# Performance work log

Measured on AMD Instinct MI355X. Metric: run time of the kernel, lower is better.

## Reference

```python
"""Hybrid diffusion / flow-matching backbone over latent tokens with a context prefix.

Inputs:  x (BATCH, SEQ, D_MODEL) noisy latent tokens on a grid of width GRID_W,
         c (BATCH, D_MODEL) per-sample conditioning vector,
         ctx (BATCH, CTX_LEN, D_MODEL) context tokens (un-noised prefix),
         c_ctx (D_MODEL,) learned constant modulation vector for context tokens,
         plus per-layer weights (stacked over layers of the same kind).
Output:  latent stream (BATCH, SEQ, D_MODEL) after DEPTH layers.

Layer i uses token mixer (i mod 2): 0 = 2-D neighbourhood attention with relative
position bias, 1 = sliding-window grouped-query attention with sink logits and 2-D
axial rotary. Each token mixer is followed by a squared-ReLU MLP. All sub-layers are
pre-RMSNorm + adaLN (shift, scale, gate). Latent queries attend in one softmax to
their local latent keys plus all context keys; context queries read context only.
"""
import jax, jax.numpy as jnp
from jax import lax

D_MODEL = 1024
BATCH = 4
SEQ = 8192
DEPTH = 2

GRID_W = 64
CTX_LEN = 256
N_MIXERS = 2
N_HEADS = 16
HEAD_DIM = D_MODEL // N_HEADS
NA_KH = 8
NA_KW = 16
SWA_KV_HEADS = 4
SWA_GROUP = N_HEADS // SWA_KV_HEADS
SWA_WINDOW = 128
SWA_BLOCK = 128
D_FF = 4 * D_MODEL
ROPE_BASE = 10000.0
NORM_EPS = 1e-6
NEG_INF = -1e30
N_NA_LAYERS = (DEPTH + 1) // 2
N_SWA_LAYERS = DEPTH // 2


def rms_norm(x, g):
    xf = x.astype(jnp.float32)
    y = xf * lax.rsqrt(jnp.mean(xf * xf, axis=-1, keepdims=True) + NORM_EPS)
    return (y * g.astype(jnp.float32)).astype(x.dtype)


def modulate(h, shift, scale):
    return h * (1 + scale) + shift


def squared_relu_mlp(h, w1, w2):
    return jnp.square(jax.nn.relu(h @ w1)) @ w2


def axial_rope_tables(L):
    t = jnp.arange(L, dtype=jnp.int32)
    row = (t // GRID_W).astype(jnp.float32)
    col = (t % GRID_W).astype(jnp.float32)
    n_freq = HEAD_DIM // 4
    inv = ROPE_BASE ** (-jnp.arange(n_freq, dtype=jnp.float32) / n_freq)
    ang = jnp.stack([row[:, None] * inv, col[:, None] * inv], axis=1)
    return jnp.cos(ang), jnp.sin(ang)


def apply_axial_rope(x, cos, sin):
    B, L, h, dh = x.shape
    xr = x.astype(jnp.float32).reshape(B, L, h, 2, 2, dh // 4)
    x1, x2 = xr[..., 0, :], xr[..., 1, :]
    cb = cos[None, :, None]
    sb = sin[None, :, None]
    out = jnp.stack([x1 * cb - x2 * sb, x1 * sb + x2 * cb], axis=-2)
    return out.reshape(B, L, h, dh).astype(x.dtype)


def context_attention(q, k, v, sink=None):
    B, C, KV, G, dh = q.shape
    s = jnp.einsum('bqkgd,bskd->bkgqs', q, k, preferred_element_type=jnp.float32) * (dh ** -0.5)
    if sink is not None:
        s_sink = jnp.broadcast_to(sink.reshape(1, KV, G, 1, 1).astype(jnp.float32), (B, KV, G, C, 1))
        s = jnp.concatenate([s, s_sink], axis=-1)
    p = jax.nn.softmax(s, axis=-1)[..., :C].astype(v.dtype)
    o = jnp.einsum('bkgqs,bskd->bqkgd', p, v)
    return o.reshape(B, C, KV * G * dh)


def neighborhood_attention(q, k, v, kc, vc, rpb):
    B, L, H, dh = q.shape
    rows = L // GRID_W
    kh = min(NA_KH, rows)
    kw = min(NA_KW, GRID_W)
    n_loc = kh * kw
    scale = dh ** -0.5
    qg = q.reshape(B, rows, GRID_W, H, dh)
    kg = k.reshape(B, rows, GRID_W, H, dh)
    vg = v.reshape(B, rows, GRID_W, H, dh)
    cols = jnp.arange(GRID_W)
    col_start = jnp.clip(cols - kw // 2, 0, GRID_W - kw)
    col_idx = col_start[:, None] + jnp.arange(kw)[None, :]
    col_off = col_idx - cols[:, None] + (NA_KW - 1)

    def one_row(r):
        r0 = jnp.clip(r - kh // 2, 0, rows - kh)
        k_rows = lax.dynamic_slice_in_dim(kg, r0, kh, axis=1)
        v_rows = lax.dynamic_slice_in_dim(vg, r0, kh, axis=1)
        k_win = k_rows[:, :, col_idx]
        v_win = v_rows[:, :, col_idx]
        q_row = lax.dynamic_index_in_dim(qg, r, axis=1, keepdims=False)
        s_loc = jnp.einsum('bqhd,bkqwhd->bhqkw', q_row, k_win,
                           preferred_element_type=jnp.float32) * scale
        row_off = r0 + jnp.arange(kh) - r + (NA_KH - 1)
        bias = rpb[:, row_off[:, None, None], col_off[None, :, :]]
        s_loc = s_loc + jnp.transpose(bias, (0, 2, 1, 3)).astype(jnp.float32)[None]
        s_ctx = jnp.einsum('bqhd,bchd->bhqc', q_row, kc,
                           preferred_element_type=jnp.float32) * scale
        s = jnp.concatenate([s_loc.reshape(B, H, GRID_W, n_loc), s_ctx], axis=-1)
        p = jax.nn.softmax(s, axis=-1).astype(v.dtype)
        p_loc = p[..., :n_loc].reshape(B, H, GRID_W, kh, kw)
        p_ctx = p[..., n_loc:]
        return (jnp.einsum('bhqkw,bkqwhd->bqhd', p_loc, v_win)
                + jnp.einsum('bhqc,bchd->bqhd', p_ctx, vc))

    out = lax.map(one_row, jnp.arange(rows))
    return jnp.transpose(out, (1, 0, 2, 3, 4)).reshape(B, L, H * dh)


def sliding_window_attention(q, k, v, kc, vc, sink):
    B, L, KV, G, dh = q.shape
    C = kc.shape[1]
    T = SWA_BLOCK
    nb = L // T
    scale = dh ** -0.5
    qb = q.reshape(B, nb, T, KV, G, dh)
    pad = jnp.zeros((B, T, KV, dh), k.dtype)
    kp = jnp.concatenate([pad, k, pad], axis=1)
    vp = jnp.concatenate([pad, v, pad], axis=1)
    rel = (jnp.arange(3 * T)[None, :] - T) - jnp.arange(T)[:, None]
    s_sink = jnp.broadcast_to(sink.reshape(1, KV, G, 1, 1).astype(jnp.float32), (B, KV, G, T, 1))

    def one_block(j):
        q_blk = lax.dynamic_index_in_dim(qb, j, axis=1, keepdims=False)
        k_blk = lax.dynamic_slice_in_dim(kp, j * T, 3 * T, axis=1)
        v_blk = lax.dynamic_slice_in_dim(vp, j * T, 3 * T, axis=1)
        kpos = (j - 1) * T + jnp.arange(3 * T)
        valid = (jnp.abs(rel) <= SWA_WINDOW) & ((kpos >= 0) & (kpos < L))[None, :]
        s_loc = jnp.einsum('bqkgd,bskd->bkgqs', q_blk, k_blk,
                           preferred_element_type=jnp.float32) * scale
        s_loc = jnp.where(valid, s_loc, NEG_INF)
        s_ctx = jnp.einsum('bqkgd,bckd->bkgqc', q_blk, kc,
                           preferred_element_type=jnp.float32) * scale
        s = jnp.concatenate([s_loc, s_ctx, s_sink], axis=-1)
        p = jax.nn.softmax(s, axis=-1).astype(v.dtype)
        return (jnp.einsum('bkgqs,bskd->bqkgd', p[..., :3 * T], v_blk)
                + jnp.einsum('bkgqc,bckd->bqkgd', p[..., 3 * T:3 * T + C], vc))

    out = lax.map(one_block, jnp.arange(nb))
    return jnp.transpose(out, (1, 0, 2, 3, 4, 5)).reshape(B, L, KV * G * dh)


def setup_inputs(seed: int = 0) -> dict:
    key = jax.random.key(seed)
    ks = jax.random.split(key, 24)
    f = jnp.float32
    d = D_MODEL
    kv_w = SWA_KV_HEADS * HEAD_DIM

    def nrm(k, shape, scale):
        return jax.random.normal(k, shape, f) * scale

    return {
        "x": nrm(ks[0], (BATCH, SEQ, d), 1.0),
        "c": nrm(ks[1], (BATCH, d), 1.0),
        "ctx": nrm(ks[2], (BATCH, CTX_LEN, d), 1.0),
        "c_ctx": nrm(ks[3], (d,), 1.0),
        "ada_w": nrm(ks[4], (DEPTH, d, 6 * d), 0.5 * d ** -0.5),
        "ada_b": nrm(ks[5], (DEPTH, 6 * d), 0.02),
        "g_mix": 1.0 + nrm(ks[6], (DEPTH, d), 0.02),
        "g_mlp": 1.0 + nrm(ks[7], (DEPTH, d), 0.02),
        "mlp_w1": nrm(ks[8], (DEPTH, d, D_FF), d ** -0.5),
        "mlp_w2": nrm(ks[9], (DEPTH, D_FF, d), D_FF ** -0.5),
        "na_wqkv": nrm(ks[10], (N_NA_LAYERS, d, 3 * d), d ** -0.5),
        "na_q_gain": 1.0 + nrm(ks[11], (N_NA_LAYERS, HEAD_DIM), 0.02),
        "na_k_gain": 1.0 + nrm(ks[12], (N_NA_LAYERS, HEAD_DIM), 0.02),
        "na_rpb": nrm(ks[13], (N_NA_LAYERS, N_HEADS, 2 * NA_KH - 1, 2 * NA_KW - 1), 0.1),
        "na_wo": nrm(ks[14], (N_NA_LAYERS, d, d), d ** -0.5),
        "swa_wqkv": nrm(ks[15], (N_SWA_LAYERS, d, d + 2 * kv_w), d ** -0.5),
        "swa_q_gain": 1.0 + nrm(ks[16], (N_SWA_LAYERS, HEAD_DIM), 0.02),
        "swa_k_gain": 1.0 + nrm(ks[17], (N_SWA_LAYERS, HEAD_DIM), 0.02),
        "swa_sink": nrm(ks[18], (N_SWA_LAYERS, N_HEADS), 0.5),
        "swa_wo": nrm(ks[19], (N_SWA_LAYERS, d, d), d ** -0.5),
    }


def reference(x, c, ctx, c_ctx, ada_w, ada_b, g_mix, g_mlp, mlp_w1, mlp_w2,
              na_wqkv, na_q_gain, na_k_gain, na_rpb, na_wo,
              swa_wqkv, swa_q_gain, swa_k_gain, swa_sink, swa_wo):
    B, L, D = x.shape
    C = ctx.shape[1]
    H, dh, KV, G = N_HEADS, HEAD_DIM, SWA_KV_HEADS, SWA_GROUP
    cos, sin = axial_rope_tables(L)
    silu_c = jax.nn.silu(c)
    silu_cc = jax.nn.silu(c_ctx)
    h_lat = x
    h_ctx = ctx
    for i in range(DEPTH):
        last = i == DEPTH - 1
        j = i // N_MIXERS
        mod_lat = (silu_c @ ada_w[i] + ada_b[i])[:, None, :]
        mod_ctx = (silu_cc @ ada_w[i] + ada_b[i])[None, None, :]
        sh1, sc1, ga1, sh2, sc2, ga2 = jnp.split(mod_lat, 6, axis=-1)
        csh1, csc1, cga1, csh2, csc2, cga2 = jnp.split(mod_ctx, 6, axis=-1)
        u_lat = modulate(rms_norm(h_lat, g_mix[i]), sh1, sc1)
        u_ctx = modulate(rms_norm(h_ctx, g_mix[i]), csh1, csc1)

        if i % N_MIXERS == 0:
            w = na_wqkv[j]
            ql, kl, vl = jnp.split((u_lat @ w).reshape(B, L, 3, H, dh), 3, axis=2)
            qc, kc, vc = jnp.split((u_ctx @ w).reshape(B, C, 3, H, dh), 3, axis=2)
            ql, kl, vl = ql[:, :, 0], kl[:, :, 0], vl[:, :, 0]
            qc, kc, vc = qc[:, :, 0], kc[:, :, 0], vc[:, :, 0]
            ql, qc = rms_norm(ql, na_q_gain[j]), rms_norm(qc, na_q_gain[j])
            kl, kc = rms_norm(kl, na_k_gain[j]), rms_norm(kc, na_k_gain[j])
            y_lat = neighborhood_attention(ql, kl, vl, kc, vc, na_rpb[j]) @ na_wo[j]
            if not last:
                y_ctx = context_attention(qc[:, :, :, None, :], kc, vc) @ na_wo[j]
        else:
            w = swa_wqkv[j]
            pl = u_lat @ w
            pc = u_ctx @ w
            kvw = KV * dh
            ql = pl[..., :D].reshape(B, L, H, dh)
            kl = pl[..., D:D + kvw].reshape(B, L, KV, dh)
            vl = pl[..., D + kvw:].reshape(B, L, KV, dh)
            qc = pc[..., :D].reshape(B, C, H, dh)
            kc = pc[..., D:D + kvw].reshape(B, C, KV, dh)
            vc = pc[..., D + kvw:].reshape(B, C, KV, dh)
            ql, qc = rms_norm(ql, swa_q_gain[j]), rms_norm(qc, swa_q_gain[j])
            kl, kc = rms_norm(kl, swa_k_gain[j]), rms_norm(kc, swa_k_gain[j])
            ql = apply_axial_rope(ql, cos, sin)
            kl = apply_axial_rope(kl, cos, sin)
            y_lat = sliding_window_attention(ql.reshape(B, L, KV, G, dh), kl, vl,
                                             kc, vc, swa_sink[j]) @ swa_wo[j]
            if not last:
                y_ctx = context_attention(qc.reshape(B, C, KV, G, dh), kc, vc,
                                          sink=swa_sink[j]) @ swa_wo[j]

        h_lat = h_lat + ga1 * y_lat
        h_lat = h_lat + ga2 * squared_relu_mlp(
            modulate(rms_norm(h_lat, g_mlp[i]), sh2, sc2), mlp_w1[i], mlp_w2[i])
        if not last:
            h_ctx = h_ctx + cga1 * y_ctx
            h_ctx = h_ctx + cga2 * squared_relu_mlp(
                modulate(rms_norm(h_ctx, g_mlp[i]), csh2, csc2), mlp_w1[i], mlp_w2[i])
    return h_lat
```

## Files before the change

kernel.hip:

```cpp
#include <hip/hip_runtime.h>
#include <hip/hip_cooperative_groups.h>
#include <cstdio>
#include <cstdint>
namespace cg = cooperative_groups;
namespace pg8 {
#define PG8_LAS __attribute__((address_space(3)))
typedef unsigned short bf16_t;
typedef short bf16x8 __attribute__((ext_vector_type(8)));
typedef float f32x4 __attribute__((ext_vector_type(4)));
typedef unsigned u32x4 __attribute__((ext_vector_type(4)));
constexpr int BM = 256, BK = 64, HALF = 128, HTB = HALF * BK * 2  , STAGE_BYTES = 8 * HTB, NXCD = 8, WGM = 8;

__host__ __device__ __forceinline__ int lds_byte(int r, int c) { const int st = (r >> 4) * 2 + (c >> 5), rr = r & 15, cc = c & 31, ob = rr * 64 + cc * 2; return st * 1024 + (ob ^ (((ob >> 9) & 1) << 5)); }
__host__ __device__ __forceinline__ void stage_rc(int b, int& R, int& C) { const int st = b / 1024, sb = b % 1024, swz = sb ^ (((sb >> 9) & 1) << 5); R = (st >> 1) * 16 + swz / 64; C = (st & 1) * 32 + (swz % 64) / 2; }
__host__ __device__ __forceinline__ int perm32(int rho) { const int n = rho >> 4, i = rho & 15; return 8 * (i >> 2) + 4 * n + (i & 3); }

struct Unit { int pm, pn, k0, nt; };
struct Gemm { const bf16_t* A; const bf16_t* Bt; int M, N, K; };

struct StaticOrder {
    int nM, nN, nwg, G, c;
    __host__ __device__ void init(int M, int N, int G_, int c_) { nM = M / BM; nN = N / BM; nwg = nM * nN; G = G_; c = c_; }
    __host__ __device__ bool next(int i, Unit& u) const {
        const long L = (long)i * G + c; if (L >= nwg) return false;
// ... 144 lines not shown
constexpr size_t WS_GAINS = 1 * MiB + 768 * 1024;
constexpr size_t WS_BND = 1 * MiB + 896 * 1024;
constexpr size_t WS_BAR = 64 * 1024;
constexpr size_t WS_ARGS = 0;
constexpr size_t WS_WQKV0 = 2 * MiB, WS_WO0 = 8 * MiB, WS_WQKV1 = 10 * MiB, WS_WO1 = 13 * MiB, WS_W1 = 16 * MiB, WS_W2 = 32 * MiB;
constexpr size_t WS_HC = 48 * MiB;
constexpr size_t WS_U = 52 * MiB;
constexpr size_t WS_Q = 118 * MiB, WS_K = 184 * MiB, WS_V = 250 * MiB, WS_O = 316 * MiB;
constexpr size_t WS_HMID = 118 * MiB;
constexpr size_t WS_PART = 382 * MiB;
constexpr size_t WS_HB = 446 * MiB;
constexpr size_t WS_END = 510 * MiB;

typedef pg8::f32x4 f32x4;
typedef pg8::bf16x8 bf16x8;
typedef unsigned short bf16_t;
typedef unsigned u32x4 __attribute__((ext_vector_type(4)));
typedef unsigned u32x2 __attribute__((ext_vector_type(2)));
typedef float f32x2_t __attribute__((ext_vector_type(2)));
typedef __bf16 bf16x2_t __attribute__((ext_vector_type(2)));
typedef short s16x4 __attribute__((ext_vector_type(4)));
__device__ __forceinline__ unsigned pkbf(float lo, float hi) { f32x2_t v = {lo, hi}; bf16x2_t b = __builtin_convertvector(v, bf16x2_t); return __builtin_bit_cast(unsigned, b); }

template <int CTRL> __device__ __forceinline__ float dppf(float v) { return __uint_as_float((unsigned)__builtin_amdgcn_update_dpp(0, (int)__float_as_uint(v), CTRL, 0xF, 0xF, true)); }
__device__ __forceinline__ float xsum4(float v) {
    auto a = __builtin_amdgcn_permlane16_swap(__float_as_uint(v), __float_as_uint(v), false, false);
    v = __uint_as_float(a[0]) + __uint_as_float(a[1]);
    auto b = __builtin_amdgcn_permlane32_swap(__float_as_uint(v), __float_as_uint(v), false, false);
    return __uint_as_float(b[0]) + __uint_as_float(b[1]);
}
__device__ __forceinline__ float wave_sum64(float v) {
    v += dppf<0xB1>(v); v += dppf<0x4E>(v); v += dppf<0x141>(v); v += dppf<0x140>(v);
    return xsum4(v);
}

struct EpiRelu2 {
    static constexpr bool PERM = true, AFTER_DRAIN = false;
    bf16_t* O; int ldc;
    __device__ __forceinline__ void operator()(const f32x4 (&acc)[2][2][4][2], const pg8::Unit& u, int wr, int wc, int fr, int fq) const {
        const int row0 = u.pm * 256 + wr * 64 + fr, col0 = u.pn * 256 + wc * 32 + 8 * fq;
#pragma unroll
        for (int ai = 0; ai < 2; ++ai)
#pragma unroll
            for (int m = 0; m < 4; ++m) { bf16_t* rowp = O + (size_t)(row0 + ai * 128 + m * 16) * ldc + col0;
#pragma unroll
                for (int bj = 0; bj < 2; ++bj) { f32x4 v0 = acc[ai][bj][m][0], v1 = acc[ai][bj][m][1];
#pragma unroll
                    for (int i = 0; i < 4; ++i) { float a = fmaxf(v0[i], 0.f), b = fmaxf(v1[i], 0.f); v0[i] = a * a; v1[i] = b * b; }
                    u32x4 w; w.x = pkbf(v0[0], v0[1]); w.y = pkbf(v0[2], v0[3]); w.z = pkbf(v1[0], v1[1]); w.w = pkbf(v1[2], v1[3]);
                    *(u32x4*)(rowp + bj * 128) = w; } }
    }
};
struct SplitOrder {
    pg8::StaticOrder lat; int S, ntc;
    __device__ void init(int N, int K, int S_, int G_, int c_) { lat.init(MLAT, N, G_, c_); S = S_; ntc = S_ ? K / 64 / S_ : 0; }
    __device__ bool next(int i, pg8::Unit& u) const {
        if (lat.next(i, u)) return true;
        const int j = i * lat.G + lat.c - lat.nwg; if (j >= 16 * S) return false;
        const int tile = j / S, ch = j - tile * S; u.pm = 128 + (tile >> 2); u.pn = tile & 3; u.k0 = ch * ntc * 64; u.nt = ntc; return true;
    }
    __device__ __forceinline__ void a_ready(const pg8::Unit&) const {}
    __device__ __forceinline__ void done(const pg8::Unit&) const {}
};
struct EpiRes {
    static constexpr bool PERM = true, AFTER_DRAIN = false;
    const void* base_lat; const float* base_ctx; void* out_lat; float* out_ctx; const float* gate; float* part; int base_f32, out_f32;
    __device__ __forceinline__ void operator()(const f32x4 (&acc)[2][2][4][2], const pg8::Unit& u, int wr, int wc, int fr, int fq) const {
        const bool isctx = u.pm >= 128; const int s = isctx ? 4 : (u.pm >> 5);
        const int col0 = u.pn * 256 + wc * 32 + 8 * fq;
        const float* gp = gate + s * 6144 + col0;
        int row0 = (isctx ? u.pm - 128 : u.pm) * 256 + wr * 64 + fr; asm volatile("" : "+v"(row0));
        f32x4 g[2][2];
#pragma unroll
        for (int bj = 0; bj < 2; ++bj) { g[bj][0] = *(const f32x4*)(gp + bj * 128); g[bj][1] = *(const f32x4*)(gp + bj * 128 + 4); }
        if (u.nt != 0) {
            float* pp = part + (size_t)(u.k0 / (u.nt * 64)) * MCTX * DM;
#pragma unroll
            for (int ai = 0; ai < 2; ++ai)
#pragma unroll
                for (int m = 0; m < 4; ++m) { float* o = pp + (size_t)(row0 + ai * 128 + m * 16) * DM + col0;
#pragma unroll
                    for (int bj = 0; bj < 2; ++bj)
#pragma unroll
                        for (int n = 0; n < 2; ++n) *(f32x4*)(o + bj * 128 + 4 * n) = g[bj][n] * acc[ai][bj][m][n]; }
            return;
        }
        const bool bf = isctx || base_f32, of = isctx || out_f32;
        const float* bpf = isctx ? base_ctx : (const float*)base_lat; float* opf = isctx ? out_ctx : (float*)out_lat;
        const bf16_t* bph = (const bf16_t*)base_lat; bf16_t* oph = (bf16_t*)out_lat;
#pragma unroll
        for (int ai = 0; ai < 2; ++ai)
#pragma unroll
            for (int m = 0; m < 4; ++m) { const size_t off = (size_t)(row0 + ai * 128 + m * 16) * DM + col0;
#pragma unroll
                for (int bj = 0; bj < 2; ++bj) {
                    f32x4 b0, b1;
                    if (bf) { b0 = *(const f32x4*)(bpf + off + bj * 128); b1 = *(const f32x4*)(bpf + off + bj * 128 + 4); }
                    else { const u32x4 w = *(const u32x4*)(bph + off + bj * 128);
                        b0 = (f32x4){__uint_as_float(w.x << 16), __uint_as_float(w.x & 0xffff0000u), __uint_as_float(w.y << 16), __uint_as_float(w.y & 0xffff0000u)};
                        b1 = (f32x4){__uint_as_float(w.z << 16), __uint_as_float(w.z & 0xffff0000u), __uint_as_float(w.w << 16), __uint_as_float(w.w & 0xffff0000u)}; }
                    const f32x4 o0 = b0 + g[bj][0] * acc[ai][bj][m][0], o1 = b1 + g[bj][1] * acc[ai][bj][m][1];
                    if (of) { *(f32x4*)(opf + off + bj * 128) = o0; *(f32x4*)(opf + off + bj * 128 + 4) = o1; }
                    else { u32x4 w; w.x = pkbf(o0[0], o0[1]); w.y = pkbf(o0[2], o0[3]); w.z = pkbf(o1[0], o1[1]); w.w = pkbf(o1[2], o1[3]); *(u32x4*)(oph + off + bj * 128) = w; } } }
    }
};
struct EpiQKV {
    static constexpr bool PERM = true, AFTER_DRAIN = false;
    bf16_t* Q; size_t kstride; int kvpitch; int nk_tiles;
    const float* gains; const float* rope;
// ... 41 lines not shown
                    u32x4 w; w.x = pkbf(v0[0], v0[1]); w.y = pkbf(v0[2], v0[3]); w.z = pkbf(v1[0], v1[1]); w.w = pkbf(v1[2], v1[3]);
                    *(u32x4*)(dst + (size_t)row * pitch + 32 * bj) = w;
                }
                asm volatile("" ::: "memory");
            }
    }
};

namespace att {
#define DMA_SYNC() do { asm volatile("s_waitcnt vmcnt(0)" ::: "memory"); __syncthreads(); } while (0)
__device__ __forceinline__ float red_max4(float v) {
    auto a = __builtin_amdgcn_permlane16_swap(__float_as_uint(v), __float_as_uint(v), false, false);
    v = fmaxf(__uint_as_float(a[0]), __uint_as_float(a[1]));
    auto b = __builtin_amdgcn_permlane32_swap(__float_as_uint(v), __float_as_uint(v), false, false);
    return fmaxf(__uint_as_float(b[0]), __uint_as_float(b[1]));
}
__device__ __forceinline__ float red_sum4(float v) {
    auto a = __builtin_amdgcn_permlane16_swap(__float_as_uint(v), __float_as_uint(v), false, false);
    v = __uint_as_float(a[0]) + __uint_as_float(a[1]);
    auto b = __builtin_amdgcn_permlane32_swap(__float_as_uint(v), __float_as_uint(v), false, false);
    return __uint_as_float(b[0]) + __uint_as_float(b[1]);
}
typedef short v4i16_t __attribute__((ext_vector_type(4)));
__device__ __forceinline__ s16x4 vtr(const LAS unsigned char* p) { return __builtin_bit_cast(s16x4, __builtin_amdgcn_ds_read_tr16_b64_v4i16((LAS v4i16_t*)p)); }
__device__ __forceinline__ bf16x8 cat8(s16x4 a, s16x4 b) { return (bf16x8){a[0], a[1], a[2], a[3], b[0], b[1], b[2], b[3]}; }
__device__ __forceinline__ bf16x8 pack8(const f32x4& a, const f32x4& b) { u32x4 w; w.x = pkbf(a[0], a[1]); w.y = pkbf(a[2], a[3]); w.z = pkbf(b[0], b[1]); w.w = pkbf(b[2], b[3]); return __builtin_bit_cast(bf16x8, w); }

struct DmaLane { unsigned koff, voff; };
__device__ __forceinline__ DmaLane dma_lane(int pitch, int col0, int w, int lane) {
    const int key = 8 * w + (lane >> 3), slot = lane & 7;
    const int c8k = slot ^ (key & 7), c8v = (((slot >> 1) ^ ((key >> 1) & 3)) << 1) | (slot & 1);
    DmaLane d; d.koff = (unsigned)((key * pitch + col0 + c8k * 8) * 2); d.voff = (unsigned)((key * pitch + col0 + c8v * 8) * 2); return d;
}
__device__ __forceinline__ void glds16(const unsigned char* sbase, unsigned voff, unsigned lds_dst) { unsigned keep;
    asm volatile("s_mov_b32 %0, m0\n\ts_mov_b32 m0, %3\n\ts_nop 0\n\tglobal_load_lds_dwordx4 %1, %2\n\ts_mov_b32 m0, %0" : "=&s"(keep) : "v"(voff), "s"(sbase), "s"(lds_dst) : "memory"); }
template <int NHT> __device__ __forceinline__ void dma_tile(LAS unsigned char* buf, const bf16_t* Kg, const bf16_t* Vg, size_t row0, int pitch, const DmaLane& d, int w) {
    const unsigned char* kb = (const unsigned char*)Kg + row0 * (size_t)pitch * 2; const unsigned char* vb = (const unsigned char*)Vg + row0 * (size_t)pitch * 2;
    const unsigned l0 = (unsigned)__builtin_amdgcn_readfirstlane((int)(unsigned)(uintptr_t)buf + w * 1024);
#pragma unroll
    for (int hh = 0; hh < NHT; ++hh) {
        glds16(kb, d.koff + hh * 128, l0 + hh * 8192);
        glds16(vb, d.voff + hh * 128, l0 + NHT * 8192 + hh * 8192); }
}

template <int NB16> __device__ __forceinline__ float exp_step(f32x4 (&S)[NB16]) {
    float sum = 0.f;
#pragma unroll
    for (int k = 0; k < NB16; ++k)
#pragma unroll
        for (int i = 0; i < 4; ++i) { S[k][i] = __builtin_amdgcn_exp2f(S[k][i]); sum += S[k][i]; }
    return sum;
}

template <int NB16> __device__ __forceinline__ void exp_only(f32x4 (&S)[NB16]) {
#pragma unroll
    for (int k = 0; k < NB16; ++k)
#pragma unroll
        for (int i = 0; i < 4; ++i) S[k][i] = __builtin_amdgcn_exp2f(S[k][i]);
}
#define ATT_ONES ((bf16x8){16256, 16256, 16256, 16256, 16256, 16256, 16256, 16256})

template <int MASK, int GPB, int SB = 1> __device__ __forceinline__ void full_tile(f32x4 (&O)[4][4], f32x4 (&ls)[4], const bf16x8 (&qf)[4][2], float negb,
                                                            const LAS unsigned char* Kt, const LAS unsigned char* Vt, int lane, int rel0) {
    const int l15 = lane & 15, g = lane >> 4, q4 = l15 >> 2;
    const LAS unsigned char* kb0 = Kt + l15 * 128;
    const int kx0 = ((g) ^ (l15 & 7)) << 4, kx1 = ((4 + g) ^ (l15 & 7)) << 4;
    const LAS unsigned char* vrow = Vt + (4 * g + q4) * 128 + (lane & 3) * 8;
    const int swz = (2 * (g & 1) + (q4 >> 1)) & 3;
    const f32x4 cinit = (f32x4){negb, negb, negb, negb};
#pragma unroll
    for (int gh = 0; gh < 4 / GPB; ++gh) {
        f32x4 S[GPB][4];
#pragma unroll
        for (int kb = 0; kb < 4; ++kb) {
            const bf16x8 kf0 = *(const LAS bf16x8*)(kb0 + (16 * kb) * 128 + kx0), kf1 = *(const LAS bf16x8*)(kb0 + (16 * kb) * 128 + kx1);
#pragma unroll
            for (int gi = 0; gi < GPB; ++gi) { S[gi][kb] = __builtin_amdgcn_mfma_f32_16x16x32_bf16(kf0, qf[GPB * gh + gi][0], cinit, 0, 0, 0);
                S[gi][kb] = __builtin_amdgcn_mfma_f32_16x16x32_bf16(kf1, qf[GPB * gh + gi][1], S[gi][kb], 0, 0, 0); } }
        bf16x8 pf[GPB][2];
#pragma unroll
        for (int gi = 0; gi < GPB; ++gi) {
            if (MASK) {
#pragma unroll
                for (int kb = 0; kb < 4; ++kb)
#pragma unroll
                    for (int i = 0; i < 4; ++i) { const int rel = rel0 + 16 * kb + 4 * g + i; S[gi][kb][i] = ((unsigned)(rel + 128) > 256u) ? NEGBIG : S[gi][kb][i]; }
            }
            exp_only<4>(S[gi]);
            pf[gi][0] = pack8(S[gi][0], S[gi][1]); pf[gi][1] = pack8(S[gi][2], S[gi][3]);
            ls[GPB * gh + gi] = __builtin_amdgcn_mfma_f32_16x16x32_bf16(ATT_ONES, pf[gi][0], ls[GPB * gh + gi], 0, 0, 0);
            ls[GPB * gh + gi] = __builtin_amdgcn_mfma_f32_16x16x32_bf16(ATT_ONES, pf[gi][1], ls[GPB * gh + gi], 0, 0, 0);
        }
#pragma unroll
        for (int kc = 0; kc < 2; ++kc)
#pragma unroll
            for (int db = 0; db < 4; ++db) {
                const LAS unsigned char* va = vrow + ((db ^ swz) << 5) + (32 * kc) * 128;
                const bf16x8 vf = cat8(vtr(va), vtr(va + 16 * 128));
#pragma unroll
                for (int gi = 0; gi < GPB; ++gi) O[GPB * gh + gi][db] = __builtin_amdgcn_mfma_f32_16x16x32_bf16(vf, pf[gi][kc], O[GPB * gh + gi][db], 0, 0, 0);
            }
        if (SB == 1) __builtin_amdgcn_sched_barrier(0); else if (SB == 2) __builtin_amdgcn_sched_barrier(0x108);
    }
}

__device__ __forceinline__ void na_local_tile(f32x4 (&O)[4][4], f32x4 (&ls)[4], const bf16x8 (&qf)[4][2], float negb,
                                              const LAS unsigned char* Kt, const LAS unsigned char* Vt, int lane, const LAS float* bias_row, bool rowvalid) {
    const int l15 = lane & 15, g = lane >> 4, q4 = l15 >> 2;
    const LAS unsigned char* kb0 = Kt + l15 * 128;
    const int kx0 = ((g) ^ (l15 & 7)) << 4, kx1 = ((4 + g) ^ (l15 & 7)) << 4;
    const LAS unsigned char* vrow = Vt + (4 * g + q4) * 128 + (lane & 3) * 8;
    const int swz = (2 * (g & 1) + (q4 >> 1)) & 3;
#pragma unroll
    for (int grp = 0; grp < 4; ++grp) {
        const int kwin = grp == 0 ? 0 : (grp == 1 ? 8 : (grp == 2 ? 24 : 32));
        f32x4 S[2];
#pragma unroll
        for (int k2 = 0; k2 < 2; ++k2) {
            const bf16x8 kf0 = *(const LAS bf16x8*)(kb0 + (kwin + 16 * k2) * 128 + kx0), kf1 = *(const LAS bf16x8*)(kb0 + (kwin + 16 * k2) * 128 + kx1);
            S[k2] = __builtin_amdgcn_mfma_f32_16x16x32_bf16(kf0, qf[grp][0], (f32x4){negb, negb, negb, negb}, 0, 0, 0);
            S[k2] = __builtin_amdgcn_mfma_f32_16x16x32_bf16(kf1, qf[grp][1], S[k2], 0, 0, 0); }
        const int c = 16 * grp + l15; const int c0 = rowvalid ? min(max(c - 8, 0), 48) : 4096;
        const LAS float* bl = bias_row + (15 - c + 4 * g);
#pragma unroll
        for (int k2 = 0; k2 < 2; ++k2)
#pragma unroll
            for (int i = 0; i < 4; ++i) { const int kc = kwin + 16 * k2 + 4 * g + i; const float bias = bl[kwin + 16 * k2 + i];
                S[k2][i] = ((unsigned)(kc - c0) < 16u) ? S[k2][i] + bias : NEGBIG; }
        exp_only<2>(S);
        const bf16x8 pf = pack8(S[0], S[1]);
        ls[grp] = __builtin_amdgcn_mfma_f32_16x16x32_bf16(ATT_ONES, pf, ls[grp], 0, 0, 0);
#pragma unroll
        for (int db = 0; db < 4; ++db) {
            const LAS unsigned char* va = vrow + ((db ^ swz) << 5) + kwin * 128;
            const bf16x8 vf = cat8(vtr(va), vtr(va + 16 * 128));
            O[grp][db] = __builtin_amdgcn_mfma_f32_16x16x32_bf16(vf, pf, O[grp][db], 0, 0, 0);
        }
        __builtin_amdgcn_sched_barrier(0x108);
    }
}

__device__ __forceinline__ void store_group(const f32x4 (&Og)[4], float inv, bf16_t* orow, int g) {
#pragma unroll
    for (int db = 0; db < 4; ++db) { u32x2 w; w.x = pkbf(Og[db][0] * inv, Og[db][1] * inv); w.y = pkbf(Og[db][2] * inv, Og[db][3] * inv);
        *(u32x2*)(orow + 16 * db + 4 * g) = w; }
}

template <int NI> __device__ __forceinline__ void ring_wait() { asm volatile("s_waitcnt vmcnt(%0)" :: "n"(2 * NI) : "memory"); __syncthreads(); }
__device__ __forceinline__ void drain_wait() { asm volatile("s_waitcnt vmcnt(0)" ::: "memory"); __syncthreads(); }
__device__ __forceinline__ int item_of(int it, int nmain, int ntotal) {
    const int bid = blockIdx.x, G = gridDim.x;
    if (G == 256 && nmain == 1024) { if (it < 4) return 128 * (bid & 7) + 32 * it + (bid >> 3); const int e = nmain + (it - 4) * 256 + bid; return e < ntotal ? e : -1; }
    const int e = bid + it * G; return e < ntotal ? e : -1;
}

constexpr int NA_BUF = 32768;
constexpr int NA_TAB = 4 * NA_BUF;
constexpr int NA_ITEMS_LAT = NB * 8 * 32, NA_ITEMS = NA_ITEMS_LAT + NB * 8;
__device__ __forceinline__ void na_phase(LAS unsigned char* lds, const bf16_t* Q, const bf16_t* K, const bf16_t* V, bf16_t* Ob, const float* rpb, float negb) {
    int tid_ = threadIdx.x; asm volatile("" : "+v"(tid_));
    const int tid = tid_, lane = tid & 63, w = __builtin_amdgcn_readfirstlane(tid >> 6), l15 = lane & 15, g = lane >> 4;
    LAS float* tab = (LAS float*)(lds + NA_TAB);
    for (int it = 0;; ++it) {
        const int item = item_of(it, NA_ITEMS_LAT, NA_ITEMS); if (item < 0) break;
        const bool isctx = item >= NA_ITEMS_LAT;
        int b, hp, rq;
        if (!isctx) { b = item >> 8; hp = (item >> 5) & 7; rq = item & 31; } else { const int j = item - NA_ITEMS_LAT; b = j >> 3; hp = j & 7; rq = 0; }
        const int hh = w >> 2, head = 2 * hp + hh;
        const size_t ctx0 = (size_t)(MLAT + b * NCTX), lat0 = (size_t)(b * SEQ);
        const int kr_lo = min(max(4 * rq - 4, 0), 120), kr_hi = min(max(4 * rq - 1, 0), 120) + 8;
        const int NT = 4 + (isctx ? 0 : kr_hi - kr_lo);
        const DmaLane dl = dma_lane(DM, hp * 128, w, lane);
#define NA_ROW0(t) ((t) < 4 ? ctx0 + 64 * (t) : ((t) < NT ? lat0 + (size_t)(kr_lo + (t) - 4) * 64 : ctx0))
        dma_tile<2>(lds, K, V, NA_ROW0(0), DM, dl, w);
        dma_tile<2>(lds + NA_BUF, K, V, NA_ROW0(1), DM, dl, w);
        dma_tile<2>(lds + 2 * NA_BUF, K, V, NA_ROW0(2), DM, dl, w);
        for (int i = tid; i < 2 * 465; i += 512) { const int h2 = i / 465, e = i - h2 * 465; tab[h2 * 512 + e] = rpb[(2 * hp + h2) * 465 + e] * LOG2E; }
        const int r = 4 * rq + (w & 3);
        const size_t qrow0 = isctx ? (size_t)(MLAT + b * NCTX + (w & 3) * 64) : (size_t)(b * SEQ + r * 64);
        bf16x8 qf[4][2];
#pragma unroll
        for (int grp = 0; grp < 4; ++grp)
#pragma unroll
            for (int ds = 0; ds < 2; ++ds) qf[grp][ds] = *(const bf16x8*)(Q + (qrow0 + 16 * grp + l15) * DM + head * 64 + 32 * ds + 8 * g);
        f32x4 O[4][4]; f32x4 ls[4];
#pragma unroll
        for (int grp = 0; grp < 4; ++grp) { ls[grp] = (f32x4){0.f, 0.f, 0.f, 0.f};
#pragma unroll
            for (int db = 0; db < 4; ++db) O[grp][db] = (f32x4){0.f, 0.f, 0.f, 0.f}; }
        const int r0w = min(max(r - 4, 0), 120);
        drain_wait();
        for (int t = 0; t < 4; ++t) {
            const LAS unsigned char* buf = lds + (t & 3) * NA_BUF;
            full_tile<0, 1, 2>(O, ls, qf, negb, buf + hh * 8192, buf + 2 * 8192 + hh * 8192, lane, 0);
            dma_tile<2>(lds + ((t + 3) & 3) * NA_BUF, K, V, NA_ROW0(t + 3), DM, dl, w);
            ring_wait<4>();
        }
        for (int t = 4; t < NT; ++t) {
            const LAS unsigned char* buf = lds + (t & 3) * NA_BUF;
            const int kr = kr_lo + t - 4; const bool rv = kr >= r0w && kr < r0w + 8;
            if (rv) na_local_tile(O, ls, qf, negb, buf + hh * 8192, buf + 2 * 8192 + hh * 8192, lane, tab + hh * 512 + (kr - r + 7) * 31, true);
            dma_tile<2>(lds + ((t + 3) & 3) * NA_BUF, K, V, NA_ROW0(t + 3), DM, dl, w);
            ring_wait<4>();
        }
#undef NA_ROW0
#pragma unroll
        for (int grp = 0; grp < 4; ++grp) { const float lt = ls[grp][0]; store_group(O[grp], __builtin_amdgcn_rcpf(lt), Ob + (qrow0 + 16 * grp + l15) * DM + head * 64, g); }
    }
}

constexpr int SW_BUF = 16384;
constexpr int SW_ITEMS = NB * 4 * 64;
__device__ __forceinline__ void swa_phase(LAS unsigned char* lds, const bf16_t* Q, const bf16_t* K, const bf16_t* V, bf16_t* Ob, const float* sink, float negb) {
    int tid_ = threadIdx.x; asm volatile("" : "+v"(tid_));
    const int tid = tid_, lane = tid & 63, w = __builtin_amdgcn_readfirstlane(tid >> 6), l15 = lane & 15, g = lane >> 4;
    for (int it = 0;; ++it) {
        const int item = item_of(it, SW_ITEMS, SW_ITEMS); if (item < 0) break;
        const int b = item >> 8, kvh = (item >> 6) & 3, tb = item & 63;
        const size_t ctx0 = (size_t)(MLAT + b * NCTX), lat0 = (size_t)(b * SEQ);
        const int i_lo = tb == 0 ? 2 : 0, i_hi = tb == 63 ? 4 : 6;
        const int NT = 4 + (i_hi - i_lo);
        const DmaLane dl = dma_lane(256, kvh * 64, w, lane);
#define SW_ROW0(t) ((t) < 4 ? ctx0 + 64 * (t) : ((t) < NT ? lat0 + (size_t)(128 * tb - 128 + 64 * (i_lo + (t) - 4)) : ctx0))
        dma_tile<1>(lds, K, V, SW_ROW0(0), 256, dl, w);
        dma_tile<1>(lds + SW_BUF, K, V, SW_ROW0(1), 256, dl, w);
        dma_tile<1>(lds + 2 * SW_BUF, K, V, SW_ROW0(2), 256, dl, w);
        const int tq = 128 * tb + 16 * w;
        const size_t qrow = (size_t)(b * SEQ + tq + l15);
        bf16x8 qf[4][2];
#pragma unroll
        for (int grp = 0; grp < 4; ++grp)
#pragma unroll
            for (int ds = 0; ds < 2; ++ds) qf[grp][ds] = *(const bf16x8*)(Q + qrow * DM + (4 * kvh + grp) * 64 + 32 * ds + 8 * g);
        f32x4 O[4][4]; f32x4 ls[4];
#pragma unroll
        for (int grp = 0; grp < 4; ++grp) { ls[grp] = (f32x4){0.f, 0.f, 0.f, 0.f};
#pragma unroll
            for (int db = 0; db < 4; ++db) O[grp][db] = (f32x4){0.f, 0.f, 0.f, 0.f}; }
        drain_wait();
        for (int t = 0; t < 4; ++t) {
            const LAS unsigned char* buf = lds + (t & 3) * SW_BUF;
            full_tile<0, 2, 2>(O, ls, qf, negb, buf, buf + 8192, lane, 0);
            dma_tile<1>(lds + ((t + 3) & 3) * SW_BUF, K, V, SW_ROW0(t + 3), 256, dl, w);
            ring_wait<2>();
        }
        for (int t = 4; t < NT; ++t) {
            const LAS unsigned char* buf = lds + (t & 3) * SW_BUF;
            const int start = 128 * tb - 128 + 64 * (i_lo + t - 4);
            if (start + 63 >= tq - 128 && start <= tq + 15 + 128)
                full_tile<1, 2, 2>(O, ls, qf, negb, buf, buf + 8192, lane, start - (tq + l15));
            dma_tile<1>(lds + ((t + 3) & 3) * SW_BUF, K, V, SW_ROW0(t + 3), 256, dl, w);
            ring_wait<2>();
        }
#undef SW_ROW0
#pragma unroll
        for (int grp = 0; grp < 4; ++grp) { const float lt = ls[grp][0] + __builtin_amdgcn_exp2f(sink[4 * kvh + grp] * LOG2E + negb);
            store_group(O[grp], __builtin_amdgcn_rcpf(lt), Ob + qrow * DM + (4 * kvh + grp) * 64, g); }
    }
}
}

__device__ __forceinline__ float wave_sum(float v) {
#pragma unroll
    for (int o = 1; o < 64; o <<= 1) v += __shfl_xor(v, o);
    return v;
}
__device__ __forceinline__ void transpose_item(const float* W, int K, int N, bf16_t* WT, bool perm, LAS float* scr, int item, int lane) {
    const int nblk = N / 32, kb = item / nblk, nb = item % nblk, k0 = 64 * kb, n0 = 32 * nb;
    const int r0 = perm ? ((n0 & ~255) + 128 * ((n0 >> 5) & 1) + 32 * ((n0 >> 6) & 3)) : n0;
#pragma unroll
    for (int i = 0; i < 32; ++i) { const int kk = 2 * i + (lane >> 5); scr[kk * 33 + (lane & 31)] = W[(size_t)(k0 + kk) * N + n0 + (lane & 31)]; }
    asm volatile("s_waitcnt lgkmcnt(0)" ::: "memory");
    const int c = lane & 7;
#pragma unroll
    for (int j = 0; j < 4; ++j) { const int n = (lane >> 3) + 8 * j; const LAS float* s = scr + (8 * c) * 33 + n;
        u32x4 o; o.x = pkbf(s[0 * 33], s[1 * 33]); o.y = pkbf(s[2 * 33], s[3 * 33]); o.z = pkbf(s[4 * 33], s[5 * 33]); o.w = pkbf(s[6 * 33], s[7 * 33]);
        *(u32x4*)(WT + (size_t)(r0 + n) * K + k0 + 8 * c) = o; }
    asm volatile("s_waitcnt lgkmcnt(0)" ::: "memory");
}

struct Args {
    const float *x, *c, *ctx, *c_ctx, *ada_w, *ada_b, *g_mix, *g_mlp, *mlp_w1, *mlp_w2, *na_wqkv, *na_q_gain, *na_k_gain, *na_rpb, *na_wo,
                *swa_wqkv, *swa_q_gain, *swa_k_gain, *swa_sink, *swa_wo;
    float* out; unsigned char* ws;
};

__device__ __forceinline__ void prologue_phase(const Args& a, LAS unsigned char* lds) {
    const int tid = threadIdx.x, lane = tid & 63, w = __builtin_amdgcn_readfirstlane(tid >> 6);
    float* mods = (float*)(a.ws + WS_MODS);
    if (blockIdx.x < 96) {
        const int l = blockIdx.x / 48, cgp = blockIdx.x % 48; const int j = 128 * cgp + 2 * lane;
        LAS float* sil = (LAS float*)(lds + 32768);
        for (int i = tid; i < 5 * DM; i += 512) { const float cv = i < 4 * DM ? a.c[i] : a.c_ctx[i - 4 * DM]; sil[i] = cv / (1.0f + __expf(-cv)); }
        __syncthreads();
        float acc[5][2];
#pragma unroll
        for (int s = 0; s < 5; ++s) { acc[s][0] = 0.f; acc[s][1] = 0.f; }
        const float* wp = a.ada_w + ((size_t)l * DM + 128 * w) * 6144 + j;
#pragma unroll 8
        for (int kk = 0; kk < 128; ++kk) { const int k = 128 * w + kk; const f32x2_t wv = *(const f32x2_t*)(wp + (size_t)kk * 6144);
#pragma unroll
            for (int s = 0; s < 5; ++s) { const float sv = sil[s * DM + k]; acc[s][0] += sv * wv.x; acc[s][1] += sv * wv.y; } }
        LAS float* part = (LAS float*)lds;
#pragma unroll
        for (int s = 0; s < 5; ++s) { part[(w * 5 + s) * 128 + 2 * lane] = acc[s][0]; part[(w * 5 + s) * 128 + 2 * lane + 1] = acc[s][1]; }
        __syncthreads();
        for (int idx = tid; idx < 640; idx += 512) { const int s = idx >> 7, col = idx & 127; float t = 0.f;
#pragma unroll
            for (int ww = 0; ww < 8; ++ww) t += part[(ww * 5 + s) * 128 + col];
// ... 181 lines not shown
#define WSP(T, off) ((T*)(ws + (off)))
#pragma unroll 1
    for (int l = 0; l < 2; ++l) {
        const int M = l == 0 ? MALL : MLAT;
#ifndef NORM_REP
#define NORM_REP 1
#endif
#pragma unroll 1
        for (int rep = 0; rep < NORM_REP; ++rep) {
        norm_phase(l == 0 ? (const void*)A->x : (const void*)WSP(bf16_t, WS_HB), l == 0, l == 0 ? A->ctx : WSP(float, WS_HC), MALL, A->g_mix + l * DM, WSP(float, WS_MODS) + l * 5 * 6144, 0, 1024, WSP(bf16_t, WS_U), WSP(const float, WS_PART), l == 0 ? 0 : 16, WSP(float, WS_HC));
        XSYNC();
        }
        {
            const int N = l == 0 ? 3072 : 1536;
            pg8::Gemm g{WSP(bf16_t, WS_U), WSP(const bf16_t, l == 0 ? WS_WQKV0 : WS_WQKV1), MALL, N, DM}; pg8::StaticOrder S; S.init(MALL, N, gridDim.x, blockIdx.x);
            EpiQKV E{WSP(bf16_t, WS_Q), (size_t)(WS_K - WS_Q) / 2, l == 0 ? DM : 256, l == 0 ? 4 : 1, WSP(float, WS_GAINS) + l * 128, l == 0 ? nullptr : WSP(const float, WS_ROPE)};
            pg8::gemm_phase<EpiQKV, pg8::StaticOrder, true, true>(lds, g, S, E);
        }
        XSYNC();
#ifndef ATT_REP
#define ATT_REP 1
#endif
#pragma unroll 1
        for (int rep = 0; rep < ATT_REP; ++rep) {
        if (l == 0) att::na_phase(lds, WSP(bf16_t, WS_Q), WSP(bf16_t, WS_K), WSP(bf16_t, WS_V), WSP(bf16_t, WS_O), A->na_rpb, -WSP(const float, WS_BND)[0]);
        else att::swa_phase(lds, WSP(bf16_t, WS_Q), WSP(bf16_t, WS_K), WSP(bf16_t, WS_V), WSP(bf16_t, WS_O), A->swa_sink, -WSP(const float, WS_BND)[1]);
        XSYNC();
        }
        {
            pg8::Gemm g{WSP(bf16_t, WS_O), WSP(const bf16_t, l == 0 ? WS_WO0 : WS_WO1), M, DM, DM}; SplitOrder S; S.init(DM, DM, l == 0 ? 4 : 0, gridDim.x, blockIdx.x);
            EpiRes E{l == 0 ? (const void*)A->x : (const void*)WSP(bf16_t, WS_HB), WSP(float, WS_HC), WSP(bf16_t, WS_HB), WSP(float, WS_HC), WSP(float, WS_MODS) + l * 5 * 6144 + 2048, WSP(float, WS_PART), l == 0, 0};
            pg8::gemm_phase<EpiRes, SplitOrder, true, true>(lds, g, S, E);
        }
        XSYNC();
#pragma unroll 1
        for (int rep = 0; rep < NORM_REP; ++rep) {
        norm_phase(WSP(bf16_t, WS_HB), 0, l == 0 ? A->ctx : WSP(float, WS_HC), M, A->g_mlp + l * DM, WSP(float, WS_MODS) + l * 5 * 6144, 3072, 4096, WSP(bf16_t, WS_U), WSP(const float, WS_PART), l == 0 ? 4 : 0, WSP(float, WS_HC));
        XSYNC();
        }
#ifndef UP_REP
#define UP_REP 1
#endif
#pragma unroll 1
        for (int rep = 0; rep < UP_REP; ++rep) {
        if (rep) XSYNC();
        {
            pg8::Gemm g{WSP(bf16_t, WS_U), WSP(const bf16_t, WS_W1) + (size_t)l * DM * DFF, M, DFF, DM}; pg8::StaticOrder S; S.init(M, DFF, gridDim.x, blockIdx.x);
            EpiRelu2 E{WSP(bf16_t, WS_HMID), DFF};
            pg8::gemm_phase<EpiRelu2, pg8::StaticOrder, true, true>(lds, g, S, E);
        }
        }
        XSYNC();
        {
            pg8::Gemm g{WSP(bf16_t, WS_HMID), WSP(const bf16_t, WS_W2) + (size_t)l * DM * DFF, M, DM, DFF}; SplitOrder S; S.init(DM, DFF, l == 0 ? 16 : 0, gridDim.x, blockIdx.x);
            EpiRes E{WSP(bf16_t, WS_HB), WSP(float, WS_HC), l == 0 ? (void*)WSP(bf16_t, WS_HB) : (void*)A->out, WSP(float, WS_HC), WSP(float, WS_MODS) + l * 5 * 6144 + 5120, WSP(float, WS_PART), 0, l == 1};
            pg8::gemm_phase<EpiRes, SplitOrder, true, true>(lds, g, S, E);
        }
        if (l == 0) XSYNC();
    }
#undef WSP
}

extern "C" void kernel_launch(void* const* d_in, const int* in_sizes, int n_in, void* d_out, int out_size, void* d_ws, size_t ws_size, hipStream_t stream) {
    static int grid_blocks = 0;
    if (grid_blocks == 0) {
        if (n_in != 20 || out_size != MLAT * DM || ws_size < WS_END) { fprintf(stderr, "kernel_launch: unexpected shapes (n_in %d out %d ws %zu)\n", n_in, out_size, ws_size); grid_blocks = -1; return; }
        int dev = 0, cus = 0, per_cu = 0;
        hipGetDevice(&dev);
        hipDeviceGetAttribute(&cus, hipDeviceAttributeMultiprocessorCount, dev);
        hipFuncSetAttribute((const void*)fwd_megakernel, hipFuncAttributeMaxDynamicSharedMemorySize, LDS_BYTES);
        hipOccupancyMaxActiveBlocksPerMultiprocessor(&per_cu, (const void*)fwd_megakernel, 512, LDS_BYTES);
        if (per_cu < 1) { fprintf(stderr, "kernel_launch: occupancy query says %d blocks per CU\n", per_cu); per_cu = 1; }
        grid_blocks = cus * per_cu;
    }
    if (grid_blocks < 0) return;
    if (hipMemsetAsync((unsigned char*)d_ws + WS_BAR, 0, XCD_BAR_WORDS * 4, stream) != hipSuccess) { fprintf(stderr, "kernel_launch: hipMemsetAsync of the barrier words failed\n"); return; }
    Args a{};
    const float** ap = (const float**)&a;
    for (int i = 0; i < 20; ++i) ap[i] = (const float*)d_in[i];
    a.out = (float*)d_out; a.ws = (unsigned char*)d_ws;
    void* args[] = {&a};
    hipError_t e = hipLaunchCooperativeKernel((const void*)fwd_megakernel, dim3(grid_blocks), dim3(512), args, LDS_BYTES, stream);
    if (e != hipSuccess) fprintf(stderr, "cooperative launch failed: %s (grid %d)\n", hipGetErrorString(e), grid_blocks);
}
```

Before: 2.093 ms.

## Compute softmax row sums with VALU, issue DMA earlier, reverse down-proj tile order

Row sums of exp scores are now accumulated as scalar adds inside the exp step and reduced across lanes at the end, instead of extra MFMAs against a ones vector. In the neighbourhood and sliding-window attention loops, the next-tile DMA is issued before computing on the current tile, which gives the copy more time to overlap with compute. The MLP down-projection gemm walks its latent tiles in reverse order in the first rounds, which may improve cache reuse of data left by the previous phase or balance load. The trade-offs are more VALU work in exchange for fewer MFMAs, and the earlier DMA requires the ring buffer to have a free slot one step sooner.

```diff
diff --git a/kernel.hip b/kernel.hip
--- a/kernel.hip
+++ b/kernel.hip
@@ -220,9 +220,10 @@
     }
 };
 struct SplitOrder {
-    pg8::StaticOrder lat; int S, ntc;
-    __device__ void init(int N, int K, int S_, int G_, int c_) { lat.init(MLAT, N, G_, c_); S = S_; ntc = S_ ? K / 64 / S_ : 0; }
+    pg8::StaticOrder lat; int S, ntc, nr;
+    __device__ void init(int N, int K, int S_, int G_, int c_, bool rev = false) { lat.init(MLAT, N, G_, c_); S = S_; ntc = S_ ? K / 64 / S_ : 0; nr = (rev && lat.nwg % G_ == 0) ? lat.nwg / G_ : 0; }
     __device__ bool next(int i, pg8::Unit& u) const {
+        if (nr > 0 && i < nr) return lat.next(nr - 1 - i, u);
         if (lat.next(i, u)) return true;
         const int j = i * lat.G + lat.c - lat.nwg; if (j >= 16 * S) return false;
         const int tile = j / S, ch = j - tile * S; u.pm = 128 + (tile >> 2); u.pn = tile & 3; u.k0 = ch * ntc * 64; u.nt = ntc; return true;
@@ -370,15 +371,7 @@
     return sum;
 }
 
-template <int NB16> __device__ __forceinline__ void exp_only(f32x4 (&S)[NB16]) {
-#pragma unroll
-    for (int k = 0; k < NB16; ++k)
-#pragma unroll
-        for (int i = 0; i < 4; ++i) S[k][i] = __builtin_amdgcn_exp2f(S[k][i]);
-}
-#define ATT_ONES ((bf16x8){16256, 16256, 16256, 16256, 16256, 16256, 16256, 16256})
-
-template <int MASK, int GPB, int SB = 1> __device__ __forceinline__ void full_tile(f32x4 (&O)[4][4], f32x4 (&ls)[4], const bf16x8 (&qf)[4][2], float negb,
+template <int MASK, int GPB, int SB = 1> __device__ __forceinline__ void full_tile(f32x4 (&O)[4][4], float (&ls)[4], const bf16x8 (&qf)[4][2], float negb,
                                                             const LAS unsigned char* Kt, const LAS unsigned char* Vt, int lane, int rel0) {
     const int l15 = lane & 15, g = lane >> 4, q4 = l15 >> 2;
     const LAS unsigned char* kb0 = Kt + l15 * 128;
@@ -404,10 +397,8 @@
 #pragma unroll
                     for (int i = 0; i < 4; ++i) { const int rel = rel0 + 16 * kb + 4 * g + i; S[gi][kb][i] = ((unsigned)(rel + 128) > 256u) ? NEGBIG : S[gi][kb][i]; }
             }
-            exp_only<4>(S[gi]);
+            ls[GPB * gh + gi] += exp_step<4>(S[gi]);
             pf[gi][0] = pack8(S[gi][0], S[gi][1]); pf[gi][1] = pack8(S[gi][2], S[gi][3]);
-            ls[GPB * gh + gi] = __builtin_amdgcn_mfma_f32_16x16x32_bf16(ATT_ONES, pf[gi][0], ls[GPB * gh + gi], 0, 0, 0);
-            ls[GPB * gh + gi] = __builtin_amdgcn_mfma_f32_16x16x32_bf16(ATT_ONES, pf[gi][1], ls[GPB * gh + gi], 0, 0, 0);
         }
 #pragma unroll
         for (int kc = 0; kc < 2; ++kc)
@@ -422,7 +413,7 @@
     }
 }
 
-__device__ __forceinline__ void na_local_tile(f32x4 (&O)[4][4], f32x4 (&ls)[4], const bf16x8 (&qf)[4][2], float negb,
+__device__ __forceinline__ void na_local_tile(f32x4 (&O)[4][4], float (&ls)[4], const bf16x8 (&qf)[4][2], float negb,
                                               const LAS unsigned char* Kt, const LAS unsigned char* Vt, int lane, const LAS float* bias_row, bool rowvalid) {
     const int l15 = lane & 15, g = lane >> 4, q4 = l15 >> 2;
     const LAS unsigned char* kb0 = Kt + l15 * 128;
@@ -445,9 +436,8 @@
 #pragma unroll
             for (int i = 0; i < 4; ++i) { const int kc = kwin + 16 * k2 + 4 * g + i; const float bias = bl[kwin + 16 * k2 + i];
                 S[k2][i] = ((unsigned)(kc - c0) < 16u) ? S[k2][i] + bias : NEGBIG; }
-        exp_only<2>(S);
+        ls[grp] += exp_step<2>(S);
         const bf16x8 pf = pack8(S[0], S[1]);
-        ls[grp] = __builtin_amdgcn_mfma_f32_16x16x32_bf16(ATT_ONES, pf, ls[grp], 0, 0, 0);
 #pragma unroll
         for (int db = 0; db < 4; ++db) {
             const LAS unsigned char* va = vrow + ((db ^ swz) << 5) + kwin * 128;
@@ -501,29 +491,29 @@
         for (int grp = 0; grp < 4; ++grp)
 #pragma unroll
             for (int ds = 0; ds < 2; ++ds) qf[grp][ds] = *(const bf16x8*)(Q + (qrow0 + 16 * grp + l15) * DM + head * 64 + 32 * ds + 8 * g);
-        f32x4 O[4][4]; f32x4 ls[4];
-#pragma unroll
-        for (int grp = 0; grp < 4; ++grp) { ls[grp] = (f32x4){0.f, 0.f, 0.f, 0.f};
+        f32x4 O[4][4]; float ls[4];
+#pragma unroll
+        for (int grp = 0; grp < 4; ++grp) { ls[grp] = 0.f;
 #pragma unroll
             for (int db = 0; db < 4; ++db) O[grp][db] = (f32x4){0.f, 0.f, 0.f, 0.f}; }
         const int r0w = min(max(r - 4, 0), 120);
         drain_wait();
         for (int t = 0; t < 4; ++t) {
+            dma_tile<2>(lds + ((t + 3) & 3) * NA_BUF, K, V, NA_ROW0(t + 3), DM, dl, w);
             const LAS unsigned char* buf = lds + (t & 3) * NA_BUF;
             full_tile<0, 1, 2>(O, ls, qf, negb, buf + hh * 8192, buf + 2 * 8192 + hh * 8192, lane, 0);
+            ring_wait<4>();
+        }
+        for (int t = 4; t < NT; ++t) {
             dma_tile<2>(lds + ((t + 3) & 3) * NA_BUF, K, V, NA_ROW0(t + 3), DM, dl, w);
-            ring_wait<4>();
-        }
-        for (int t = 4; t < NT; ++t) {
             const LAS unsigned char* buf = lds + (t & 3) * NA_BUF;
             const int kr = kr_lo + t - 4; const bool rv = kr >= r0w && kr < r0w + 8;
             if (rv) na_local_tile(O, ls, qf, negb, buf + hh * 8192, buf + 2 * 8192 + hh * 8192, lane, tab + hh * 512 + (kr - r + 7) * 31, true);
-            dma_tile<2>(lds + ((t + 3) & 3) * NA_BUF, K, V, NA_ROW0(t + 3), DM, dl, w);
             ring_wait<4>();
         }
 #undef NA_ROW0
 #pragma unroll
-        for (int grp = 0; grp < 4; ++grp) { const float lt = ls[grp][0]; store_group(O[grp], __builtin_amdgcn_rcpf(lt), Ob + (qrow0 + 16 * grp + l15) * DM + head * 64, g); }
+        for (int grp = 0; grp < 4; ++grp) { const float lt = red_sum4(ls[grp]); store_group(O[grp], __builtin_amdgcn_rcpf(lt), Ob + (qrow0 + 16 * grp + l15) * DM + head * 64, g); }
     }
 }
 
@@ -550,29 +540,29 @@
         for (int grp = 0; grp < 4; ++grp)
 #pragma unroll
             for (int ds = 0; ds < 2; ++ds) qf[grp][ds] = *(const bf16x8*)(Q + qrow * DM + (4 * kvh + grp) * 64 + 32 * ds + 8 * g);
-        f32x4 O[4][4]; f32x4 ls[4];
-#pragma unroll
-        for (int grp = 0; grp < 4; ++grp) { ls[grp] = (f32x4){0.f, 0.f, 0.f, 0.f};
+        f32x4 O[4][4]; float ls[4];
+#pragma unroll
+        for (int grp = 0; grp < 4; ++grp) { ls[grp] = 0.f;
 #pragma unroll
             for (int db = 0; db < 4; ++db) O[grp][db] = (f32x4){0.f, 0.f, 0.f, 0.f}; }
         drain_wait();
         for (int t = 0; t < 4; ++t) {
+            dma_tile<1>(lds + ((t + 3) & 3) * SW_BUF, K, V, SW_ROW0(t + 3), 256, dl, w);
             const LAS unsigned char* buf = lds + (t & 3) * SW_BUF;
             full_tile<0, 2, 2>(O, ls, qf, negb, buf, buf + 8192, lane, 0);
+            ring_wait<2>();
+        }
+        for (int t = 4; t < NT; ++t) {
             dma_tile<1>(lds + ((t + 3) & 3) * SW_BUF, K, V, SW_ROW0(t + 3), 256, dl, w);
-            ring_wait<2>();
-        }
-        for (int t = 4; t < NT; ++t) {
             const LAS unsigned char* buf = lds + (t & 3) * SW_BUF;
             const int start = 128 * tb - 128 + 64 * (i_lo + t - 4);
             if (start + 63 >= tq - 128 && start <= tq + 15 + 128)
                 full_tile<1, 2, 2>(O, ls, qf, negb, buf, buf + 8192, lane, start - (tq + l15));
-            dma_tile<1>(lds + ((t + 3) & 3) * SW_BUF, K, V, SW_ROW0(t + 3), 256, dl, w);
             ring_wait<2>();
         }
 #undef SW_ROW0
 #pragma unroll
-        for (int grp = 0; grp < 4; ++grp) { const float lt = ls[grp][0] + __builtin_amdgcn_exp2f(sink[4 * kvh + grp] * LOG2E + negb);
+        for (int grp = 0; grp < 4; ++grp) { const float lt = red_sum4(ls[grp]) + __builtin_amdgcn_exp2f(sink[4 * kvh + grp] * LOG2E + negb);
             store_group(O[grp], __builtin_amdgcn_rcpf(lt), Ob + qrow * DM + (4 * kvh + grp) * 64, g); }
     }
 }
@@ -860,7 +850,7 @@
         }
         XSYNC();
         {
-            pg8::Gemm g{WSP(bf16_t, WS_HMID), WSP(const bf16_t, WS_W2) + (size_t)l * DM * DFF, M, DM, DFF}; SplitOrder S; S.init(DM, DFF, l == 0 ? 16 : 0, gridDim.x, blockIdx.x);
+            pg8::Gemm g{WSP(bf16_t, WS_HMID), WSP(const bf16_t, WS_W2) + (size_t)l * DM * DFF, M, DM, DFF}; SplitOrder S; S.init(DM, DFF, l == 0 ? 16 : 0, gridDim.x, blockIdx.x, true);
             EpiRes E{WSP(bf16_t, WS_HB), WSP(float, WS_HC), l == 0 ? (void*)WSP(bf16_t, WS_HB) : (void*)A->out, WSP(float, WS_HC), WSP(float, WS_MODS) + l * 5 * 6144 + 5120, WSP(float, WS_PART), 0, l == 1};
             pg8::gemm_phase<EpiRes, SplitOrder, true, true>(lds, g, S, E);
         }
```

Measured after the change: 2.082 ms. Within noise of the previous version (-0.5%).
